# Kernel tuning notes

Hardware: AMD Instinct MI355X
Metric: run time of the kernel (lower is better)

Reference implementation:

```python
"""Hybrid decoder layer: parallel differential-attention and RG-LRU branches with sigmoid-gated merge, then a squared-ReLU MLP.

Input  x: (BATCH, SEQ, D_MODEL) float32.
Output  : (BATCH, SEQ, D_MODEL).
Per layer:
  h = RMSNorm(x)
  [q | k | v | x_rnn | g_rnn | gate_attn | gate_rnn] = h @ W_in   (single combined projection)
  A = differential attention (QK-norm, shared T5 relative bias, causal)
  R = GeLU(g_rnn) * RG-LRU(CausalConv4(x_rnn))
  x = x + (sigmoid(gate_attn) * (A @ P_attn) + sigmoid(gate_rnn) * (R @ P_rnn)) @ W_out
  x = x + relu(RMSNorm(x) @ W_up)^2 @ W_down
"""
import math
import jax, jax.numpy as jnp
from jax import lax
import numpy as np

D_MODEL = 1024
BATCH = 8
SEQ = 4096
DEPTH = 1

N_HEADS = 8
HEAD_DIM = 64
V_DIM = 2 * HEAD_DIM
QK_WIDTH = N_HEADS * 2 * HEAD_DIM
ATTN_WIDTH = N_HEADS * V_DIM
LRU_WIDTH = D_MODEL
LRU_BLOCKS = 8
LRU_BLOCK = LRU_WIDTH // LRU_BLOCKS
CONV_WIDTH = 4
LRU_C = 8.0
D_FF = 4 * D_MODEL
N_BUCKETS = 32
MAX_DISTANCE = 128
Q_BLOCK = 128
EPS = 1e-6
IN_WIDTH = 3 * QK_WIDTH // 2 * 0 + QK_WIDTH + QK_WIDTH + ATTN_WIDTH + 2 * LRU_WIDTH + 2 * D_MODEL


def rmsnorm(x, g):
    x32 = x.astype(jnp.float32)
    y = x32 * lax.rsqrt(jnp.mean(jnp.square(x32), axis=-1, keepdims=True) + EPS)
    return (y * g.astype(jnp.float32)).astype(x.dtype)


def rel_bucket(n):
    max_exact = N_BUCKETS // 2
    n = jnp.maximum(n, 0)
    nf = jnp.maximum(n, 1).astype(jnp.float32)
    large = max_exact + (jnp.log(nf / max_exact) / math.log(MAX_DISTANCE / max_exact)
                         * (N_BUCKETS - max_exact)).astype(jnp.int32)
    large = jnp.minimum(large, N_BUCKETS - 1)
    return jnp.where(n < max_exact, n, large)


def diff_attention(q, k, v, q_g, k_g, rel_bias, lam, subln_g, lambda_init):
    B, S = q.shape[0], q.shape[1]
    q = rmsnorm(q, q_g)
    k = rmsnorm(k, k_g)
    nb = S // Q_BLOCK
    qb = jnp.transpose(q.reshape(B, nb, Q_BLOCK, N_HEADS, 2, HEAD_DIM), (1, 0, 2, 3, 4, 5))
    k_pos = jnp.arange(S, dtype=jnp.int32)
    scale = HEAD_DIM ** -0.5
    bias_tab = rel_bias.astype(jnp.float32)

    def one_block(args):
        q_blk, blk = args
        q_pos = blk * Q_BLOCK + jnp.arange(Q_BLOCK, dtype=jnp.int32)
        rel = q_pos[:, None] - k_pos[None, :]
        bias = jnp.transpose(bias_tab[rel_bucket(rel)], (2, 0, 1))
        logits = jnp.einsum('bqhcd,bkhcd->bhcqk', q_blk, k).astype(jnp.float32) * scale
        logits = logits + bias[None, :, None]
        logits = jnp.where(rel >= 0, logits, -jnp.inf)
        p = jax.nn.softmax(logits, axis=-1)
        attn = p[:, :, 0] - lam * p[:, :, 1]
        return jnp.einsum('bhqk,bkhe->bqhe', attn.astype(v.dtype), v)

    out = lax.map(one_block, (qb, jnp.arange(nb, dtype=jnp.int32)))
    out = jnp.transpose(out, (1, 0, 2, 3, 4)).reshape(B, S, N_HEADS, V_DIM)
    out = rmsnorm(out, subln_g) * (1.0 - lambda_init)
    return out.reshape(B, S, ATTN_WIDTH)


def rg_lru_branch(xr, gr, conv_w, conv_b, w_a, b_a, w_x, b_x, lru_lambda):
    B, S, W = xr.shape
    gate = jax.nn.gelu(gr)
    xpad = jnp.pad(xr, ((0, 0), (CONV_WIDTH - 1, 0), (0, 0)))
    xc = conv_b
    for tap in range(CONV_WIDTH):
        xc = xc + xpad[:, tap:tap + S] * conv_w[tap]
    xblk = xc.reshape(B, S, LRU_BLOCKS, LRU_BLOCK)
    r = jax.nn.sigmoid(jnp.einsum('bsne,nef->bsnf', xblk, w_a) + b_a).reshape(B, S, W)
    i = jax.nn.sigmoid(jnp.einsum('bsne,nef->bsnf', xblk, w_x) + b_x).reshape(B, S, W)
    log_a = -LRU_C * r.astype(jnp.float32) * jax.nn.softplus(-lru_lambda.astype(jnp.float32))
    a = jnp.exp(log_a)
    mult = jnp.sqrt(-jnp.expm1(2.0 * log_a))
    b = mult * (i * xc).astype(jnp.float32)

    def combine(c1, c2):
        a1, b1 = c1
        a2, b2 = c2
        return a1 * a2, a2 * b1 + b2

    _, h = lax.associative_scan(combine, (a, b), axis=1)
    return (h.astype(xr.dtype)) * gate


def setup_inputs(seed: int = 0) -> dict:
    key = jax.random.key(seed)
    ks = jax.random.split(key, 24)
    f32 = jnp.float32
    nrm = lambda k, shape, scale: jax.random.normal(k, shape, f32) * scale
    gain = lambda k, shape: 1.0 + 0.05 * jax.random.normal(k, shape, f32)
    x = jax.random.normal(ks[0], (BATCH, SEQ, D_MODEL), f32)
    u = jax.random.uniform(ks[15], (DEPTH, LRU_WIDTH), f32, minval=0.9, maxval=0.999)
    a0 = u ** (1.0 / LRU_C)
    lru_lambda = jnp.log(a0) - jnp.log1p(-a0)
    return {
        'x': x,
        'norm_mix_g': gain(ks[1], (DEPTH, D_MODEL)),
        'w_in': nrm(ks[2], (DEPTH, D_MODEL, IN_WIDTH), D_MODEL ** -0.5),
        'q_norm_g': gain(ks[3], (DEPTH, HEAD_DIM)),
        'k_norm_g': gain(ks[4], (DEPTH, HEAD_DIM)),
        'lambda_q1': nrm(ks[5], (DEPTH, HEAD_DIM), 0.1),
        'lambda_k1': nrm(ks[6], (DEPTH, HEAD_DIM), 0.1),
        'lambda_q2': nrm(ks[7], (DEPTH, HEAD_DIM), 0.1),
        'lambda_k2': nrm(ks[8], (DEPTH, HEAD_DIM), 0.1),
        'subln_g': gain(ks[9], (DEPTH, V_DIM)),
        'conv_w': nrm(ks[10], (DEPTH, CONV_WIDTH, LRU_WIDTH), CONV_WIDTH ** -0.5),
        'conv_b': nrm(ks[11], (DEPTH, LRU_WIDTH), 0.02),
        'w_rg_a': nrm(ks[12], (DEPTH, LRU_BLOCKS, LRU_BLOCK, LRU_BLOCK), LRU_BLOCK ** -0.5),
        'b_rg_a': nrm(ks[13], (DEPTH, LRU_BLOCKS, LRU_BLOCK), 0.02),
        'w_rg_x': nrm(ks[14], (DEPTH, LRU_BLOCKS, LRU_BLOCK, LRU_BLOCK), LRU_BLOCK ** -0.5),
        'b_rg_x': nrm(ks[16], (DEPTH, LRU_BLOCKS, LRU_BLOCK), 0.02),
        'lru_lambda': lru_lambda,
        'w_proj_attn': nrm(ks[17], (DEPTH, ATTN_WIDTH, D_MODEL), ATTN_WIDTH ** -0.5),
        'w_proj_rnn': nrm(ks[18], (DEPTH, LRU_WIDTH, D_MODEL), LRU_WIDTH ** -0.5),
        'w_out': nrm(ks[19], (DEPTH, D_MODEL, D_MODEL), D_MODEL ** -0.5),
        'norm_mlp_g': gain(ks[20], (DEPTH, D_MODEL)),
        'w_up': nrm(ks[21], (DEPTH, D_MODEL, D_FF), D_MODEL ** -0.5),
        'w_down': nrm(ks[22], (DEPTH, D_FF, D_MODEL), D_FF ** -0.5),
        'rel_bias': nrm(ks[23], (N_BUCKETS, N_HEADS), 0.5),
    }


def reference(x, norm_mix_g, w_in, q_norm_g, k_norm_g, lambda_q1, lambda_k1, lambda_q2, lambda_k2,
              subln_g, conv_w, conv_b, w_rg_a, b_rg_a, w_rg_x, b_rg_x, lru_lambda,
              w_proj_attn, w_proj_rnn, w_out, norm_mlp_g, w_up, w_down, rel_bias):
    B, S, _ = x.shape
    offs = np.cumsum([QK_WIDTH, QK_WIDTH, ATTN_WIDTH, LRU_WIDTH, LRU_WIDTH, D_MODEL]).tolist()
    for l in range(DEPTH):
        lambda_init = 0.8 - 0.6 * math.exp(-0.3 * l)
        h = rmsnorm(x, norm_mix_g[l])
        proj = jnp.einsum('bsd,de->bse', h, w_in[l])
        q, k, v, xr, gr, g_attn, g_rnn = jnp.split(proj, offs, axis=-1)
        q = q.reshape(B, S, N_HEADS, 2, HEAD_DIM)
        k = k.reshape(B, S, N_HEADS, 2, HEAD_DIM)
        v = v.reshape(B, S, N_HEADS, V_DIM)
        lam = (jnp.exp(jnp.sum(lambda_q1[l].astype(jnp.float32) * lambda_k1[l].astype(jnp.float32)))
               - jnp.exp(jnp.sum(lambda_q2[l].astype(jnp.float32) * lambda_k2[l].astype(jnp.float32)))
               + lambda_init)
        attn_out = diff_attention(q, k, v, q_norm_g[l], k_norm_g[l], rel_bias, lam, subln_g[l], lambda_init)
        rnn_out = rg_lru_branch(xr, gr, conv_w[l], conv_b[l], w_rg_a[l], b_rg_a[l],
                                w_rg_x[l], b_rg_x[l], lru_lambda[l])
        y_attn = jnp.einsum('bse,ed->bsd', attn_out, w_proj_attn[l])
        y_rnn = jnp.einsum('bse,ed->bsd', rnn_out, w_proj_rnn[l])
        merged = jax.nn.sigmoid(g_attn) * y_attn + jax.nn.sigmoid(g_rnn) * y_rnn
        x = x + jnp.einsum('bsd,de->bse', merged, w_out[l])
        h2 = rmsnorm(x, norm_mlp_g[l])
        up = jnp.square(jax.nn.relu(jnp.einsum('bsd,df->bsf', h2, w_up[l])))
        x = x + jnp.einsum('bsf,fd->bsd', up, w_down[l])
    return x
```

## Files before the change

kernel.hip:

```cpp
#include <hip/hip_runtime.h>
#include <cstdio>
#include <cstdint>

constexpr int BATCH = 8, SEQ = 4096, DM = 1024, M = BATCH * SEQ, NH = 8, FF = 4096, NIN = 7168;
constexpr float EPS = 1e-6f;
constexpr float LOG2E = 1.4426950408889634f;
constexpr float C2 = 0.125f * LOG2E;
constexpr float LAMBDA_INIT = 0.2f;

namespace pg8 {
#define PG8_LAS __attribute__((address_space(3)))
typedef unsigned short bf16_t;
typedef short bf16x8 __attribute__((ext_vector_type(8)));
typedef float f32x4 __attribute__((ext_vector_type(4)));
typedef unsigned u32x4 __attribute__((ext_vector_type(4)));
typedef unsigned u32x2 __attribute__((ext_vector_type(2)));
constexpr int BM = 256, BK = 64, HALF = 128, HTB = HALF * BK * 2, STAGE_BYTES = 8 * HTB, NXCD = 8, WGM = 8;

__host__ __device__ __forceinline__ int lds_byte(int r, int c) { const int st = (r >> 4) * 2 + (c >> 5), rr = r & 15, cc = c & 31, ob = rr * 64 + cc * 2; return st * 1024 + (ob ^ (((ob >> 9) & 1) << 5)); }
__host__ __device__ __forceinline__ void stage_rc(int b, int& R, int& C) { const int st = b / 1024, sb = b % 1024, swz = sb ^ (((sb >> 9) & 1) << 5); R = (st >> 1) * 16 + swz / 64; C = (st & 1) * 32 + (swz % 64) / 2; }
__host__ __device__ __forceinline__ int perm32(int rho) { const int n = rho >> 4, i = rho & 15; return 8 * (i >> 2) + 4 * n + (i & 3); }

struct Unit { int pm, pn, z; };
struct Gemm { const bf16_t* A; const bf16_t* Bt; const bf16_t* A2; const bf16_t* Bt2; size_t abs, abs2; int M, N, K; };

struct StaticOrder {
    int nM, nN, nwg, G, c; bool rot = false;
    __host__ __device__ void init(int M_, int N_, int G_, int c_) { nM = M_ / BM; nN = N_ / BM; nwg = nM * nN; G = G_; c = c_; }
    __host__ __device__ bool next(int i, Unit& u) const {
        const long L = (long)i * G + c; if (L >= nwg) return false;
        int wgid = (int)L; { const int q = nwg / NXCD, r = nwg % NXCD, xcd = wgid % NXCD, off = wgid / NXCD; wgid = (xcd < r ? xcd * (q + 1) : r * (q + 1) + (xcd - r) * q) + off; }
        const int nig = WGM * nN, gid = wgid / nig, fm = gid * WGM, gsz = (nM - fm) < WGM ? (nM - fm) : WGM;
        u.pm = fm + ((wgid % nig) % gsz); u.pn = (wgid % nig) / gsz; u.z = 0;
        if (rot) { const int slot = u.pn & 3, t = u.pn >> 2; u.pn = ((t + 2 * slot) % 7) * 4 + slot; }
        return true;
    }
};
struct PairOrder {
    StaticOrder base;
    __host__ __device__ void init(int M_, int N_, int G_, int c_) { base.init(M_, N_, G_, c_); }
    __host__ __device__ bool next(int i, Unit& u) const { if (!base.next(i >> 1, u)) return false; u.z = i & 1; return true; }
};

__device__ __forceinline__ unsigned cvt_pk_bf16(float lo, float hi) { unsigned r; asm volatile("v_cvt_pk_bf16_f32 %0, %1, %2" : "=v"(r) : "v"(lo), "v"(hi)); return r; }
__device__ __forceinline__ float bf_lo(unsigned w) { return __uint_as_float(w << 16); }
__device__ __forceinline__ float bf_hi(unsigned w) { return __uint_as_float(w & 0xffff0000u); }
__device__ __forceinline__ float sigmoid_f(float x) { return __builtin_amdgcn_rcpf(1.0f + __builtin_amdgcn_exp2f(-LOG2E * x)); }
__device__ __forceinline__ float gelu_tanh_f(float x) { const float u = x * (1.0f + 0.044715f * x * x); return x * sigmoid_f(1.5957691216057308f * u); }


struct EpiIn {
    static constexpr bool PERM = true, KEEP = false;
    bf16_t* out0; size_t bse, sect_stride; const float* qg; const float* kg;
    __device__ __forceinline__ void operator()(f32x4 (&acc)[2][2][4][2], const Unit& u, int wr, int wc, int fr, int fq) const {
        const int type = u.pn >> 2, colt = (u.pn & 3) * BM;
        bf16_t* base = out0 + (size_t)(u.pm >> 4) * bse + (size_t)type * sect_stride;
        const int row0 = (u.pm & 15) * BM + wr * 64 + fr;
        if (type <= 1) {
            const float* g = type == 0 ? qg : kg; const float sc = type == 0 ? C2 : 1.0f;
            f32x4 gv[2][2];
#pragma unroll
            for (int bj = 0; bj < 2; ++bj)
#pragma unroll
                for (int n = 0; n < 2; ++n) gv[bj][n] = *(const f32x4*)(g + 32 * bj + 8 * fq + 4 * n) * sc;
            const int col0 = colt + 64 * wc + 8 * fq;
#pragma unroll
            for (int ai = 0; ai < 2; ++ai)
// ... 90 lines not shown
                    *(u32x4*)(rowp + bj * HALF) = w; }
                ss += __shfl_xor(ss, 16); ss += __shfl_xor(ss, 32);
                if (fq == 0) atomicAdd(rowsq + row, ss); } }
    }
};

struct EpiUp {
    static constexpr bool PERM = true, KEEP = false;
    const float* __restrict__ rowsq; bf16_t* __restrict__ out; size_t bse;
    mutable float rinv_c[2][4]; mutable int pm_c;
    __device__ __forceinline__ void operator()(f32x4 (&acc)[2][2][4][2], const Unit& u, int wr, int wc, int fr, int fq) const {
        const int row0 = u.pm * BM + wr * 64 + fr, col0 = u.pn * BM + wc * 32 + 8 * fq;
        if (u.pm != pm_c) {
            float rs[2][4];
#pragma unroll
            for (int ai = 0; ai < 2; ++ai)
#pragma unroll
                for (int m = 0; m < 4; ++m) rs[ai][m] = rowsq[row0 + ai * HALF + m * 16];
#pragma unroll
            for (int ai = 0; ai < 2; ++ai)
#pragma unroll
                for (int m = 0; m < 4; ++m) rinv_c[ai][m] = __builtin_amdgcn_rsqf(rs[ai][m] * (1.0f / DM) + EPS);
            pm_c = u.pm; }
#pragma unroll
        for (int ai = 0; ai < 2; ++ai)
#pragma unroll
            for (int m = 0; m < 4; ++m) { const int row = row0 + ai * HALF + m * 16; const float rinv = rinv_c[ai][m];
                bf16_t* rowp = out + (size_t)(u.pm >> 4) * bse + (size_t)(row & 4095) * FF + col0;
#pragma unroll
                for (int bj = 0; bj < 2; ++bj) { f32x4 v0 = acc[ai][bj][m][0] * rinv, v1 = acc[ai][bj][m][1] * rinv;
#pragma unroll
                    for (int i = 0; i < 4; ++i) { const float a = fmaxf(v0[i], 0.f), b = fmaxf(v1[i], 0.f); v0[i] = a * a; v1[i] = b * b; }
                    u32x4 w; w.x = cvt_pk_bf16(v0[0], v0[1]); w.y = cvt_pk_bf16(v0[2], v0[3]); w.z = cvt_pk_bf16(v1[0], v1[1]); w.w = cvt_pk_bf16(v1[2], v1[3]);
                    __builtin_nontemporal_store(w, (u32x4*)(rowp + bj * HALF)); } }
    }
};

struct EpiDown {
    static constexpr bool PERM = true, KEEP = false;
    const bf16_t* __restrict__ xn2; float* __restrict__ dst; size_t bse;
    __device__ __forceinline__ void operator()(f32x4 (&acc)[2][2][4][2], const Unit& u, int wr, int wc, int fr, int fq) const {
        const int row0 = u.pm * BM + wr * 64 + fr, col0 = u.pn * BM + wc * 32 + 8 * fq;
        u32x4 rv[2][4][2];
#pragma unroll
        for (int ai = 0; ai < 2; ++ai)
#pragma unroll
            for (int m = 0; m < 4; ++m)
#pragma unroll
                for (int bj = 0; bj < 2; ++bj) rv[ai][m][bj] = *(const u32x4*)(xn2 + (size_t)(u.pm >> 4) * bse + (size_t)((row0 + ai * HALF + m * 16) & 4095) * DM + col0 + bj * HALF);
#pragma unroll
        for (int ai = 0; ai < 2; ++ai)
#pragma unroll
            for (int m = 0; m < 4; ++m)
#pragma unroll
                for (int bj = 0; bj < 2; ++bj) { const u32x4 g = rv[ai][m][bj]; float* rowp = dst + (size_t)(row0 + ai * HALF + m * 16) * DM + col0 + bj * HALF;
                    const f32x4 r0 = (f32x4){bf_lo(g.x), bf_hi(g.x), bf_lo(g.y), bf_hi(g.y)}, r1 = (f32x4){bf_lo(g.z), bf_hi(g.z), bf_lo(g.w), bf_hi(g.w)};
                    *(f32x4*)(rowp) = r0 + acc[ai][bj][m][0]; *(f32x4*)(rowp + 4) = r1 + acc[ai][bj][m][1]; }
    }
};

template <class Epi, class Sched, bool ALIGN_EPI = false, bool SP2 = false>
__device__ __forceinline__ void gemm_phase(PG8_LAS unsigned char* lds, const Gemm g, const Sched& S, const Epi& E) {
    const int tid = threadIdx.x, wid = __builtin_amdgcn_readfirstlane(tid >> 6), lane = tid & 63, wr = wid >> 2, wc = wid & 3, fr = lane & 15, fq = lane >> 4;
    const int K = g.K, nt = K / BK;
    unsigned voffA[2], voffB[2];
#pragma unroll
    for (int i = 0; i < 2; ++i) { int R, C; stage_rc(tid * 16 + i * 8192, R, C); const int Rb = Epi::PERM ? ((R & ~31) + perm32(R & 31)) : R;
// ... 122 lines not shown
#define LAS __attribute__((address_space(3)))
typedef unsigned short bf16;
typedef unsigned v4u __attribute__((ext_vector_type(4)));
typedef unsigned v2u __attribute__((ext_vector_type(2)));
typedef float f32x4 __attribute__((ext_vector_type(4)));
typedef float f32x16 __attribute__((ext_vector_type(16)));
typedef short bf16x8 __attribute__((ext_vector_type(8)));
typedef short s16x4 __attribute__((ext_vector_type(4)));
typedef GAS unsigned gu32;
#define RLX_AGENT __ATOMIC_RELAXED, __HIP_MEMORY_SCOPE_AGENT
#define LDS_WAIT() asm volatile("s_waitcnt lgkmcnt(0)" ::: "memory")
#define VM_WAIT() asm volatile("s_waitcnt vmcnt(0)" ::: "memory")
typedef float f32x2_c __attribute__((ext_vector_type(2))); typedef __bf16 bf16x2_c __attribute__((ext_vector_type(2)));
__device__ __forceinline__ unsigned pk2(float lo, float hi) { f32x2_c v = {lo, hi}; bf16x2_c b = __builtin_convertvector(v, bf16x2_c); return __builtin_bit_cast(unsigned, b); }
__device__ __forceinline__ unsigned f2bf(float f) { return pk2(f, 0.f) & 0xffffu; }
__device__ __forceinline__ float bflo(unsigned w) { return __uint_as_float(w << 16); }
__device__ __forceinline__ float bfhi(unsigned w) { return __uint_as_float(w & 0xffff0000u); }

constexpr size_t MiB = 1u << 20;
constexpr size_t WS_CTL = 0, CTL_ZERO_BYTES = 2 * MiB;
constexpr size_t WS_ROWSQ = 512 * 1024;
constexpr size_t WS_WIN = 2 * MiB, WS_WPA = 16 * MiB, WS_WPR = 18 * MiB, WS_WOUT = 20 * MiB, WS_WUP = 22 * MiB, WS_WDN = 30 * MiB;
constexpr size_t WS_WGA = 38 * MiB, WS_WGX = WS_WGA + 256 * 1024;
constexpr size_t WS_B0 = 48 * MiB, BST = 56 * MiB, SEC = 8 * MiB;
constexpr size_t O_Q = 0, O_K = SEC, O_V = 2 * SEC, O_XR = 3 * SEC, O_GG = 4 * SEC, O_SGA = 5 * SEC, O_SGR = 6 * SEC;
constexpr size_t O_XN2 = O_Q;
constexpr size_t O_MERGED = O_SGR;
constexpr size_t O_UP = O_K;
constexpr size_t WS_END = WS_B0 + 8 * BST;
constexpr size_t DBS = 16 * MiB, DO_R = 8 * MiB;
constexpr int CW_BAR = 4096, CW_QBAR = 262144;

constexpr int RING_OFF = 0, RING_BYTES = 131072;
constexpr int LDSCTL_OFF = 160768, MISC_OFF = LDSCTL_OFF + 320;
constexpr int LDS_BYTES = 163840;

#define XB_TMO      128
#define XB_XCNT(j)  (256  + 64 * (j))
#define XB_XSUB(j)  (1280 + 64 * (j))
#define XB_XGEN(j)  (2304 + 64 * (j))
#define XB_TOP      3328
#define XB_TOPGEN   3392
#define XCD_BAR_WORDS 3456
#define XB_SPIN_CAP (1u << 18)
__device__ __forceinline__ unsigned xb_ld(unsigned* p)              { return __hip_atomic_load(p, __ATOMIC_RELAXED, __HIP_MEMORY_SCOPE_AGENT); }
__device__ __forceinline__ unsigned xb_add(unsigned* p, unsigned v) { return __hip_atomic_fetch_add(p, v, __ATOMIC_RELAXED, __HIP_MEMORY_SCOPE_AGENT); }
__device__ __forceinline__ unsigned xb_xcc_id() { return (unsigned)__builtin_amdgcn_s_getreg((3 << 11) | 20) & 0xFu; }
#define XB_SPIN(cond, bar) do { unsigned _sp = 0; while (cond) { __builtin_amdgcn_s_sleep(1); \
    if ((++_sp & 255u) == 0u) { if (xb_ld(&(bar)[XB_TMO])) break; if (_sp > XB_SPIN_CAP) { atomicAdd(&(bar)[XB_TMO], 1u); break; } } } } while (0)
struct XcdBarrier { unsigned* bar; unsigned x; volatile LAS unsigned* st; unsigned members; };
__device__ __forceinline__ XcdBarrier xcd_barrier_post(unsigned* bar, volatile LAS unsigned* st, unsigned members) {
    XcdBarrier b; b.bar = bar; b.x = xb_xcc_id(); b.st = st; b.members = members;
    if (threadIdx.x == 0) (void)xb_add(&bar[XB_XCNT(b.x)], 1u);
    return b;
}
__device__ __forceinline__ void xcd_barrier_complete(unsigned* bar, unsigned x, unsigned G, unsigned& nloc, unsigned& nx) {
    unsigned sum, cnt, mine, sp = 0u;
    for (;;) {
        sum = 0u; cnt = 0u; mine = 0u;
#pragma unroll
        for (unsigned j = 0; j < 16; ++j) { const unsigned c = xb_ld(&bar[XB_XCNT(j)]); sum += c; cnt += (c > 0u) ? 1u : 0u; mine = (j == x) ? c : mine; }
        if (sum == G) break;
        __builtin_amdgcn_s_sleep(1);
        if ((++sp & 255u) == 0u) { if (xb_ld(&bar[XB_TMO])) break; if (sp > XB_SPIN_CAP) { atomicAdd(&bar[XB_TMO], 1u); break; } }
    }
    nloc = mine > 0u ? mine : 1u; nx = cnt > 0u ? cnt : 1u;
}
// ... 176 lines not shown
#pragma unroll
            for (int sg = 0; sg < 2; ++sg) { float hh = pAe[sg] * cin + pHe[sg];
#pragma unroll
                for (int rg = 0; rg < 4; ++rg) { hh = pav[sg][rg] * hh + pbv[sg][rg];
                    *(LAS unsigned short*)(hl + (32 * rbw + 16 * sg + 4 * kq + rg) * HS + (cbw * 16 + f) * 2) = (unsigned short)f2bf(hh); }
                cin = pAt[sg] * cin + pHt[sg]; }
        }
        if (st < NST) {
            LAS float* sum = (LAS float*)(L + L_SUM + (st & 1) * 1024);
            f32x4_t gaa[2], gxx[2]; bf16x8 af[2][4];
#pragma unroll
            for (int sg = 0; sg < 2; ++sg) { gaa[sg] = (f32x4_t){0.f, 0.f, 0.f, 0.f}; gxx[sg] = (f32x4_t){0.f, 0.f, 0.f, 0.f};
#pragma unroll
                for (int ks = 0; ks < 4; ++ks) af[sg][ks] = *(const LAS bf16x8*)(img + (32 * rbw + 16 * sg + f) * XS + (ks * 32 + 8 * kq) * 2); }
#pragma unroll
            for (int ks = 0; ks < 4; ++ks)
#pragma unroll
                for (int sg = 0; sg < 2; ++sg) { gaa[sg] = __builtin_amdgcn_mfma_f32_16x16x32_bf16(af[sg][ks], Ba[ks], gaa[sg], 0, 0, 0); gxx[sg] = __builtin_amdgcn_mfma_f32_16x16x32_bf16(af[sg][ks], Bx[ks], gxx[sg], 0, 0, 0); }
#pragma unroll
            for (int sg = 0; sg < 2; ++sg) { const int row0 = 32 * rbw + 16 * sg;
                const f32x4_t ga = gaa[sg], gx = gxx[sg];
#pragma unroll
                for (int rg = 0; rg < 4; ++rg) {
                    const float xc = __uint_as_float((unsigned)(*(const LAS unsigned short*)(img + (row0 + 4 * kq + rg) * XS + cib * 2)) << 16);
                    const float r = __builtin_amdgcn_rcpf(1.0f + __builtin_amdgcn_exp2f(__builtin_fmaf(ga[rg], -LOG2E, nba)));
                    const float iv = __builtin_amdgcn_rcpf(1.0f + __builtin_amdgcn_exp2f(__builtin_fmaf(gx[rg], -LOG2E, nbx)));
                    const float a = __builtin_amdgcn_exp2f(r * k_a);
                    const float m1 = __builtin_fmaf(-a, a, 1.0f);
                    av[sg][rg] = a; bv[sg][rg] = __builtin_amdgcn_sqrtf(m1) * (iv * xc); }
                float A = av[sg][0], H = bv[sg][0];
#pragma unroll
                for (int j = 1; j < 4; ++j) { H = av[sg][j] * H + bv[sg][j]; A *= av[sg][j]; }
                { const auto pa = __builtin_amdgcn_permlane16_swap(__float_as_uint(A), __float_as_uint(A), false, false), ph = __builtin_amdgcn_permlane16_swap(__float_as_uint(H), __float_as_uint(H), false, false);
                  if (kq & 1) { const float A1 = __uint_as_float(pa[0]), H1 = __uint_as_float(ph[0]); H = A * H1 + H; A = A * A1; } }
                { const auto pa = __builtin_amdgcn_permlane16_swap(__float_as_uint(A), __float_as_uint(A), false, false), ph = __builtin_amdgcn_permlane16_swap(__float_as_uint(H), __float_as_uint(H), false, false);
                  const auto qa = __builtin_amdgcn_permlane32_swap(pa[1], pa[1], false, false), qh = __builtin_amdgcn_permlane32_swap(ph[1], ph[1], false, false);
                  if (kq >= 2) { const float A2 = __uint_as_float(qa[0]), H2 = __uint_as_float(qh[0]); H = A * H2 + H; A = A * A2; } }
                { const auto pa = __builtin_amdgcn_permlane16_swap(__float_as_uint(A), __float_as_uint(A), false, false), ph = __builtin_amdgcn_permlane16_swap(__float_as_uint(H), __float_as_uint(H), false, false);
                  const auto qa = __builtin_amdgcn_permlane32_swap(pa[1], pa[1], false, false), qh = __builtin_amdgcn_permlane32_swap(ph[1], ph[1], false, false);
                  At[sg] = __uint_as_float(qa[1]); Ht[sg] = __uint_as_float(qh[1]);
                  Ae[sg] = (kq & 1) ? __uint_as_float(pa[0]) : __uint_as_float(qa[0]); He[sg] = (kq & 1) ? __uint_as_float(ph[0]) : __uint_as_float(qh[0]);
                  if (kq == 0) { Ae[sg] = 1.f; He[sg] = 0.f; } } }
            if (kq == 0) { sum[((cbw * 4 + rbw) * 16 + f) * 2] = At[1] * At[0]; sum[((cbw * 4 + rbw) * 16 + f) * 2 + 1] = At[1] * Ht[0] + Ht[1]; }
        }
#pragma unroll
        for (int sg = 0; sg < 2; ++sg) { pAe[sg] = Ae[sg]; pHe[sg] = He[sg]; pAt[sg] = At[sg]; pHt[sg] = Ht[sg];
#pragma unroll
            for (int rg = 0; rg < 4; ++rg) { pav[sg][rg] = av[sg][rg]; pbv[sg][rg] = bv[sg][rg]; } }
        gv2 = gv1; gv1 = gv0;
    }
#undef LRU_LOAD
    LDS_WAIT(); __builtin_amdgcn_s_barrier(); asm volatile("" ::: "memory");
}
__device__ __forceinline__ void phase(Frame& F) { for (int it = F.vcu; it < NITEMS; it += F.G) item(F, it); }
}

namespace att {
constexpr int SLOTK = 8192, SLOTV = 16384;
constexpr int L_K = 0, L_V = 4 * SLOTK, L_STG = L_V + 3 * SLOTV, L_WS = L_STG + 8 * 8192, L_TAB = L_WS + 8 * 256, TABN = 704, TREL = 447, L_END = L_TAB + 4 * TABN * 4;
static_assert(L_END <= LDSCTL_OFF, "attention lds");
typedef LAS const char* lds_cptr;
typedef short v4i16_t __attribute__((ext_vector_type(4)));
typedef float f32x2_t __attribute__((ext_vector_type(2))); typedef __bf16 bf16x2_t __attribute__((ext_vector_type(2)));
#define SBAR() __builtin_amdgcn_sched_barrier(0)
#define PIN(x) asm volatile("" : "+v"(x))
#define MF(a, b, c) __builtin_amdgcn_mfma_f32_32x32x16_bf16(a, b, c, 0, 0, 0)
#define WAIT_BAR(N) asm volatile("s_waitcnt vmcnt(" #N ") lgkmcnt(0)\n\ts_barrier" ::: "memory")
__device__ __forceinline__ int crow(int r, int hi) { return (r & 3) + 8 * (r >> 2) + 4 * hi; }
__device__ __forceinline__ void glds16(const void* gsrc, unsigned lds_dst) { unsigned keep;
    asm volatile("s_mov_b32 %0, m0\n\ts_mov_b32 m0, %2\n\ts_nop 0\n\tglobal_load_lds_dwordx4 %1, off\n\ts_mov_b32 m0, %0" : "=&s"(keep) : "v"(gsrc), "s"(lds_dst) : "memory"); }
__device__ __forceinline__ unsigned cvtpk_s(float lo, float hi) { f32x2_t v = {lo, hi}; bf16x2_t b = __builtin_convertvector(v, bf16x2_t); return __builtin_bit_cast(unsigned, b); }
__device__ __forceinline__ void kload2(bf16x8* kf, lds_cptr kp, int d0) { kf[2 * d0] = *(const LAS bf16x8*)(kp + d0 * 2048); kf[2 * d0 + 1] = *(const LAS bf16x8*)(kp + d0 * 2048 + 512); }
__device__ __forceinline__ s16x4 vtr(lds_cptr p) { return __builtin_bit_cast(s16x4, __builtin_amdgcn_ds_read_tr16_b64_v4i16((LAS v4i16_t*)p)); }
__device__ __forceinline__ int bucket_of(int n) {
    if (n < 16) return n;
    int bk = 16;
    bk += (n >= 19); bk += (n >= 21); bk += (n >= 24); bk += (n >= 27); bk += (n >= 31); bk += (n >= 35); bk += (n >= 40); bk += (n >= 46);
    bk += (n >= 52); bk += (n >= 59); bk += (n >= 67); bk += (n >= 77); bk += (n >= 87); bk += (n >= 99); bk += (n >= 113);
    return bk;
}
__device__ __forceinline__ void bias_init(f32x16& p0, f32x16& p1, const LAS char* bp) {
    typedef float f32x4_t __attribute__((ext_vector_type(4)));
    const f32x4_t a0 = *(const LAS f32x4_t*)(bp), a1 = *(const LAS f32x4_t*)(bp + 32), a2 = *(const LAS f32x4_t*)(bp + 64), a3 = *(const LAS f32x4_t*)(bp + 96);
    const f32x4_t b0 = *(const LAS f32x4_t*)(bp + 128), b1 = *(const LAS f32x4_t*)(bp + 160), b2 = *(const LAS f32x4_t*)(bp + 192), b3 = *(const LAS f32x4_t*)(bp + 224);
    p0 = (f32x16){a0[0], a0[1], a0[2], a0[3], a1[0], a1[1], a1[2], a1[3], a2[0], a2[1], a2[2], a2[3], a3[0], a3[1], a3[2], a3[3]};
    p1 = (f32x16){b0[0], b0[1], b0[2], b0[3], b1[0], b1[1], b1[2], b1[3], b2[0], b2[1], b2[2], b2[3], b3[0], b3[1], b3[2], b3[3]};
}
__device__ __forceinline__ void pv(f32x16* o, int vb, bf16x8 pa0, bf16x8 pa1, bf16x8 pa2, bf16x8 pa3) {
#pragma unroll
    for (int d0 = 0; d0 < 4; ++d0) { s16x4 lo[4], hi[4];
#pragma unroll
        for (int ks = 0; ks < 4; ++ks) {
// ... 9 lines not shown
struct PassSrc { const bf16* ksrc; const bf16* vsrc; const bf16* qw; };
__device__ __forceinline__ PassSrc pass_src(int b, int h, int qb, int c, const bf16* Q, const bf16* K, const bf16* V, int lane, int wid) {
    const size_t bb = (size_t)b * (BST / 2); PassSrc p;
    p.ksrc = K + bb + h * 128 + c * 64 + (long)lane * DM + wid * 8;
    p.vsrc = V + bb + h * 128 + (long)(16 * (wid & 3) + (lane >> 2)) * DM + (wid >> 2) * 32 + (lane & 3) * 8;
    p.qw = Q + bb + (long)(qb * 256 + wid * 32 + (lane & 31)) * DM + h * 128 + c * 64 + (lane >> 5) * 8;
    return p;
}
#define ATT_DMA_K(src, t) glds16((src) + (long)(t) * 64 * DM, (unsigned)__builtin_amdgcn_readfirstlane(kdst + ((t) & 3) * SLOTK))
#define ATT_DMA_V(src, t, voff) do { glds16((src) + (long)(t) * 64 * DM, (unsigned)__builtin_amdgcn_readfirstlane(vdst + (voff))); \
                                     glds16((src) + (long)(t) * 64 * DM + 64, (unsigned)__builtin_amdgcn_readfirstlane(vdst + (voff) + 8192)); } while (0)

__device__ __forceinline__ void apass(int b, int h, int qb, int c, bool first, bool has_next, const PassSrc nx, const bf16* K, const bf16* V, bf16* O, LAS unsigned char* lds, float lam,
                                      const float* rel_bias, const float* subln_g, bf16x8 (&qr)[4], int& sl_prev, int& sl_cur, int& sl_next) {
    const int tid = threadIdx.x, lane = tid & 63, r32 = lane & 31, hi = lane >> 5; const int wid = __builtin_amdgcn_readfirstlane(tid >> 6);
    const int q0 = qb * 256, NT = 4 * qb + 4;
    const unsigned lds0 = (unsigned)(uintptr_t)lds;
    LAS float* wsf = (LAS float*)(lds + L_WS) + wid * 64;
    LAS float* tab = (LAS float*)(lds + L_TAB);
    LAS unsigned short* stg = (LAS unsigned short*)(lds + L_STG) + wid * 4096;
    const int qpos = q0 + wid * 32 + r32;
    const int vb0 = (int)(lds0 + L_V) + ((lane >> 4) & 1) * 32 + (lane & 3) * 8 + (4 * hi + ((lane & 15) >> 2)) * 64;
    const lds_cptr vp0 = (lds_cptr)(lds + L_V) + ((lane >> 4) & 1) * 32 + (lane & 3) * 8 + (4 * hi + ((lane & 15) >> 2)) * 64;
    const lds_cptr kp0 = (lds_cptr)(lds + L_K) + hi * 1024 + r32 * 16;
    const f32x16 ZERO = f32x16{};
    const unsigned kdst = lds0 + L_K + wid * 1024, vdst = lds0 + L_V + wid * 1024;
#define ROT() do { sl_prev = sl_cur; sl_cur = sl_next; sl_next = (sl_next == 2 * SLOTV) ? 0 : sl_next + SLOTV; } while (0)
    if (!first) ROT();
    if (c == 0) {
        const float b31 = rel_bias[31 * NH + h];
        for (int j = tid; j < TABN; j += 512) { const int rel = TREL - j;
            const float v = rel < 0 ? -INFINITY : (rel < 113 ? (rel_bias[bucket_of(rel) * NH + h] - b31) * LOG2E : 0.f);
#pragma unroll
            for (int cc = 0; cc < 4; ++cc) if (j - cc >= 0) tab[cc * TABN + j - cc] = v; }
        asm volatile("s_waitcnt lgkmcnt(0)\n\ts_barrier" ::: "memory"); }
    const int cpy = (3 - qpos) & 3;
    const LAS char* tabl = (const LAS char*)tab + cpy * (TABN * 4) + 4 * (TREL - qpos + 4 * hi - cpy);
    {
        const PassSrc cu = pass_src(b, h, qb, c, nullptr, K, V, lane, wid);
        const bf16* ksrc = cu.ksrc; const bf16* vsrc = cu.vsrc;
#define DMA_K(t) ATT_DMA_K(ksrc, t)
#define DMA_V(t, voff) ATT_DMA_V(vsrc, t, voff)
        f32x16 o[4];
#pragma unroll
        for (int d0 = 0; d0 < 4; ++d0) o[d0] = f32x16{};
        float l_reg = 0.f;
        f32x16 pA0, pA1, pB0, pB1; bf16x8 kf[8]; s16x4 vlo[3], vhi[3]; v4u pw0, pw1, pw2, pw3;
#define EX(v) __builtin_amdgcn_exp2f(v)
#define PKW(P, i) cvtpk_s(P[i], P[(i) + 1])
#pragma unroll
        for (int d0 = 0; d0 < 4; ++d0) kload2(kf, kp0, d0);
        if (NT <= 6) { bias_init(pA0, pA1, tabl); pA0 = MF(kf[0], qr[0], pA0); pA1 = MF(kf[1], qr[0], pA1); }
        else { pA0 = MF(kf[0], qr[0], ZERO); pA1 = MF(kf[1], qr[0], ZERO); }
        pA0 = MF(kf[2], qr[1], pA0); pA1 = MF(kf[3], qr[1], pA1);
        pA0 = MF(kf[4], qr[2], pA0); pA1 = MF(kf[5], qr[2], pA1); pA0 = MF(kf[6], qr[3], pA0); pA1 = MF(kf[7], qr[3], pA1);
#pragma unroll
        for (int r = 0; r < 16; ++r) { pA0[r] = EX(pA0[r]); pA1[r] = EX(pA1[r]); }
        asm volatile("s_waitcnt lgkmcnt(0)\n\ts_barrier" ::: "memory");
        DMA_K(3); DMA_V(1, sl_next); ROT();
        kload2(kf, kp0 + SLOTK, 0); kload2(kf, kp0 + SLOTK, 1);
#define PAF(k) __builtin_bit_cast(bf16x8, pw##k)
#define VFR(i) (bf16x8){vlo[(i) % 3][0], vlo[(i) % 3][1], vlo[(i) % 3][2], vlo[(i) % 3][3], vhi[(i) % 3][0], vhi[(i) % 3][1], vhi[(i) % 3][2], vhi[(i) % 3][3]}
#define VRD(i) do { vlo[(i) % 3] = vtr(vp_ + (((i) & 3) * 4096 + ((i) >> 2) * 1024)); vhi[(i) % 3] = vtr(vp_ + (((i) & 3) * 4096 + ((i) >> 2) * 1024 + 512)); } while (0)
#define KRD(G, d0) do { if (G) { kload2(kf, knx_, d0); } } while (0)
#define GAPA(MFX, a0, a1, a2, a3, W0, W1, PW) do { MFX; sacc += a0; sacc += a1; sacc += a2; sacc += a3; W0; W1; PIN(PW); PIN(sacc); SBAR(); } while (0)
#define GAPB(MFX, X, i) do { MFX; X[i] = EX(X[i]); X[(i) + 1] = EX(X[(i) + 1]); PIN(X); SBAR(); } while (0)
#define STEP(C0, C1, P0, P1, t, BANDF, GK, GV, GL) do { SBAR(); \
    const lds_cptr vp_ = vp0 + sl_prev; const lds_cptr kcu_ = kp0 + ((t) & 3) * SLOTK; const lds_cptr knx_ = kp0 + (((t) + 1) & 3) * SLOTK; \
    if (BANDF) { bias_init(C0, C1, tabl + (t) * 256); } \
    kload2(kf, kcu_, 2); kload2(kf, kcu_, 3); \
// ... 5 lines not shown
    GAPA(C0 = MF(kf[2], qr[1], C0),   P0[10], P0[11], P0[12], P0[13], pw1[0] = PKW(P0, 8),  pw1[1] = PKW(P0, 10), pw1); \
    GAPA(C1 = MF(kf[3], qr[1], C1),   P0[14], P0[15], P1[0], P1[1],   pw1[2] = PKW(P0, 12), pw1[3] = PKW(P0, 14), pw1); \
    GAPA(C0 = MF(kf[4], qr[2], C0),   P1[2], P1[3], P1[4], P1[5],     pw2[0] = PKW(P1, 0),  pw2[1] = PKW(P1, 2),  pw2); \
    GAPA(C1 = MF(kf[5], qr[2], C1),   P1[6], P1[7], P1[8], P1[9],     pw2[2] = PKW(P1, 4),  pw2[3] = PKW(P1, 6),  pw2); \
    VRD(0); SBAR(); GAPA(C0 = MF(kf[6], qr[3], C0), P1[10], P1[11], P1[12], P1[13], pw3[0] = PKW(P1, 8),  pw3[1] = PKW(P1, 10), pw3); \
    VRD(1); SBAR(); GAPA(C1 = MF(kf[7], qr[3], C1), P1[14], P1[15], 0.f, 0.f,       pw3[2] = PKW(P1, 12), pw3[3] = PKW(P1, 14), pw3); \
    l_reg += sacc; \
    if (GK) DMA_K((t) + 3); if (GV) DMA_V((t) + 1, sl_next); \
    SBAR(); \
    VRD(2);              SBAR(); GAPB(o[0] = MF(PAF(0), VFR(0),  o[0]), C0, 0); \
    VRD(3);              SBAR(); GAPB(o[1] = MF(PAF(0), VFR(1),  o[1]), C0, 2); \
    VRD(4);              SBAR(); GAPB(o[2] = MF(PAF(0), VFR(2),  o[2]), C0, 4); \
    VRD(5);              SBAR(); GAPB(o[3] = MF(PAF(0), VFR(3),  o[3]), C0, 6); \
    VRD(6);              SBAR(); GAPB(o[0] = MF(PAF(1), VFR(4),  o[0]), C0, 8); \
    VRD(7);  KRD(GL, 0); SBAR(); GAPB(o[1] = MF(PAF(1), VFR(5),  o[1]), C0, 10); \
    VRD(8);              SBAR(); GAPB(o[2] = MF(PAF(1), VFR(6),  o[2]), C0, 12); \
    VRD(9);              SBAR(); GAPB(o[3] = MF(PAF(1), VFR(7),  o[3]), C0, 14); \
    VRD(10);             SBAR(); GAPB(o[0] = MF(PAF(2), VFR(8),  o[0]), C1, 0); \
    VRD(11);             SBAR(); GAPB(o[1] = MF(PAF(2), VFR(9),  o[1]), C1, 2); \
    VRD(12);             SBAR(); GAPB(o[2] = MF(PAF(2), VFR(10), o[2]), C1, 4); \
    VRD(13); KRD(GL, 1); SBAR(); GAPB(o[3] = MF(PAF(2), VFR(11), o[3]), C1, 6); \
    VRD(14);             SBAR(); GAPB(o[0] = MF(PAF(3), VFR(12), o[0]), C1, 8); \
    VRD(15);             SBAR(); GAPB(o[1] = MF(PAF(3), VFR(13), o[1]), C1, 10); \
                                 GAPB(o[2] = MF(PAF(3), VFR(14), o[2]), C1, 12); \
                                 GAPB(o[3] = MF(PAF(3), VFR(15), o[3]), C1, 14); \
    } while (0)
        int t = 1;
        for (; t + 7 < NT; t += 2) {
            STEP(pB0, pB1, pA0, pA1, t, false, true, true, true);     WAIT_BAR(3); ROT();
            STEP(pA0, pA1, pB0, pB1, t + 1, false, true, true, true); WAIT_BAR(3); ROT();
        }
#define ENDW(tt) do { if ((tt) + 3 < NT) { WAIT_BAR(3); } else if ((tt) + 2 < NT) { WAIT_BAR(2); } else { WAIT_BAR(0); } } while (0)
        for (; t + 1 < NT; t += 2) {
            STEP(pB0, pB1, pA0, pA1, t, true, (t + 3 < NT), (t + 1 < NT), (t + 1 < NT));     ENDW(t);     ROT();
            STEP(pA0, pA1, pB0, pB1, t + 1, true, (t + 4 < NT), (t + 2 < NT), (t + 2 < NT)); ENDW(t + 1); ROT();
        }
        if (has_next) { ATT_DMA_K(nx.ksrc, 0); ATT_DMA_V(nx.vsrc, 0, sl_next); ATT_DMA_K(nx.ksrc, 1); ATT_DMA_K(nx.ksrc, 2); }
        STEP(pB0, pB1, pA0, pA1, NT - 1, true, false, false, false);
        { float sacc = pB0[0] + pB0[1];
#pragma unroll
          for (int r = 2; r < 16; ++r) sacc += pB0[r];
#pragma unroll
          for (int r = 0; r < 16; ++r) sacc += pB1[r];
          l_reg += sacc;
          pw0 = (v4u){PKW(pB0, 0), PKW(pB0, 2), PKW(pB0, 4), PKW(pB0, 6)}; pw1 = (v4u){PKW(pB0, 8), PKW(pB0, 10), PKW(pB0, 12), PKW(pB0, 14)};
          pw2 = (v4u){PKW(pB1, 0), PKW(pB1, 2), PKW(pB1, 4), PKW(pB1, 6)}; pw3 = (v4u){PKW(pB1, 8), PKW(pB1, 10), PKW(pB1, 12), PKW(pB1, 14)};
          SBAR(); pv(o, vb0 + sl_cur, PAF(0), PAF(1), PAF(2), PAF(3)); }
#undef GAPA
#undef GAPB
        if (has_next) {
#pragma unroll
            for (int d0 = 0; d0 < 4; ++d0) qr[d0] = *reinterpret_cast<const bf16x8*>(nx.qw + d0 * 16);
        }
#undef DMA_K
#undef DMA_V
#undef EX
#undef PKW
#undef PAF
#undef VFR
#undef VRD
#undef KRD
#undef STEP
#undef ENDW
        { auto rr = __builtin_amdgcn_permlane32_swap(__float_as_uint(l_reg), __float_as_uint(l_reg), false, false); l_reg = __uint_as_float(rr[0]) + __uint_as_float(rr[1]); }
        int le = lane; asm volatile("" : "+v"(le));
        const int r32e = le & 31, hie = le >> 5;
        if (hie == 0) wsf[32 + r32e] = __builtin_amdgcn_rcpf(l_reg);
// ... 108 lines not shown
    }
#define GRID_BAR() do { if (N_LAUNCHES != PER_PHASE) xcd_barrier(bar); } while (0)
#define GROUP_BAR() do { if (N_LAUNCHES != PER_PHASE) { if (grouped) xcd_barrier(gbar); else xcd_barrier(bar); } } while (0)
#define QUAD_BAR() do { if (N_LAUNCHES != PER_PHASE) { if (grouped) xcd_barrier(qbar); else xcd_barrier(bar); } } while (0)
    const int lo = args.ph_lo, hi = args.ph_hi;
#define IN(k) (lo <= (k) && (k) < hi)
#define BOTH(k) (IN(k) && IN((k) + 1))
    unsigned char* ws = args.ws;
    const bf16* XN = (const bf16*)F.out; const bf16* AO = (const bf16*)F.out; const bf16* R = (const bf16*)((const unsigned char*)F.out + DO_R);
    unsigned char* wb = ws + WS_B0;

    if (IN(0)) { p0_prologue(F); if (BOTH(0)) GRID_BAR(); }

    if (IN(1)) {
        pg8::Gemm g{XN, (const bf16*)(ws + WS_WIN), nullptr, nullptr, DBS, 0, M, NIN, DM}; pg8::StaticOrder S; S.init(M, NIN, F.G, (int)blockIdx.x); S.rot = true;
        pg8::EpiIn E{(bf16*)(wb + O_Q), BST / 2, SEC / 2, F.in[3], F.in[4]};
        pg8::gemm_phase<pg8::EpiIn, pg8::StaticOrder, PG8_ALIGN, PG8_SP2>(F.lds + RING_OFF, g, S, E);
        if (IN(3)) GROUP_BAR();
    }
    if (IN(3)) { lru::phase(F); att::phase(F); if (IN(4)) GROUP_BAR(); }
    if (IN(4)) {
        pg8::Gemm g{AO, (const bf16*)(ws + WS_WPA), R, (const bf16*)(ws + WS_WPR), DBS, DBS, M, DM, DM}; pg8::PairOrder S; S.init(M, DM, F.G, (int)blockIdx.x);
        pg8::EpiMerge E{(const bf16*)(wb + O_SGA), (const bf16*)(wb + O_SGR), (bf16*)(wb + O_MERGED), BST / 2};
        pg8::gemm_phase<pg8::EpiMerge, pg8::PairOrder, PG8_ALIGN, PG8_SP2>(F.lds + RING_OFF, g, S, E);
        if (BOTH(4)) GROUP_BAR();
    }
    if (IN(5)) {
        pg8::Gemm g{(const bf16*)(wb + O_MERGED), (const bf16*)(ws + WS_WOUT), nullptr, nullptr, BST, 0, M, DM, DM}; pg8::StaticOrder S; S.init(M, DM, F.G, (int)blockIdx.x);
        pg8::EpiX1 E{F.in[0], (bf16*)(wb + O_XN2), (float*)(ws + WS_ROWSQ), BST / 2};
        pg8::gemm_phase<pg8::EpiX1, pg8::StaticOrder, PG8_ALIGN, PG8_SP2>(F.lds + RING_OFF, g, S, E);
        if (BOTH(5)) QUAD_BAR();
    }
    if (IN(6)) {
        pg8::Gemm g{(const bf16*)(wb + O_XN2), (const bf16*)(ws + WS_WUP), nullptr, nullptr, BST, 0, M, FF, DM}; pg8::StaticOrder S; S.init(M, FF, F.G, (int)blockIdx.x);
        pg8::EpiUp E{(const float*)(ws + WS_ROWSQ), (bf16*)(wb + O_UP), BST / 2, {{0.f, 0.f, 0.f, 0.f}, {0.f, 0.f, 0.f, 0.f}}, -1};
        pg8::gemm_phase<pg8::EpiUp, pg8::StaticOrder, PG8_ALIGN, PG8_SP2>(F.lds + RING_OFF, g, S, E);
        if (BOTH(6)) QUAD_BAR();
    }
    if (IN(7)) {
        pg8::Gemm g{(const bf16*)(wb + O_UP), (const bf16*)(ws + WS_WDN), nullptr, nullptr, BST, 0, M, DM, FF}; pg8::StaticOrder S; S.init(M, DM, F.G, (int)blockIdx.x);
        pg8::EpiDown E{(const bf16*)(wb + O_XN2), F.out, BST / 2};
        pg8::gemm_phase<pg8::EpiDown, pg8::StaticOrder, PG8_ALIGN, PG8_SP2>(F.lds + RING_OFF, g, S, E);
    }
#undef GROUP_BAR
#undef QUAD_BAR
#undef IN
#undef BOTH
#undef GRID_BAR
}

extern "C" void kernel_launch(void* const* d_in, const int* in_sizes, int n_in, void* d_out, int out_size, void* d_ws, size_t ws_size, hipStream_t stream) {
    static int grid = 0;
    if (grid == 0) {
        if (n_in != 24 || in_sizes[0] != M * DM || out_size != M * DM || ws_size < WS_END) {
            fprintf(stderr, "kernel_launch: unexpected shapes: n_in %d in0 %d out %d ws %zu (need %zu)\n", n_in, n_in > 0 ? in_sizes[0] : -1, out_size, ws_size, (size_t)WS_END); grid = -1; return; }
        int dev = 0, cus = 0, per_cu = 0;
        if (hipGetDevice(&dev) != hipSuccess || hipDeviceGetAttribute(&cus, hipDeviceAttributeMultiprocessorCount, dev) != hipSuccess) { grid = -1; return; }
        if (hipFuncSetAttribute((const void*)fwd_kernel, hipFuncAttributeMaxDynamicSharedMemorySize, LDS_BYTES) != hipSuccess) { fprintf(stderr, "kernel_launch: hipFuncSetAttribute failed\n"); grid = -1; return; }
        if (hipOccupancyMaxActiveBlocksPerMultiprocessor(&per_cu, (const void*)fwd_kernel, NWAVES * 64, LDS_BYTES) != hipSuccess || per_cu < 1) {
            fprintf(stderr, "kernel_launch: occupancy query reports %d workgroups per CU\n", per_cu); per_cu = 1; }
        (void)hipGetLastError();
        grid = cus;
    }
    if (grid < 0) return;
    if (hipMemsetAsync((char*)d_ws + WS_CTL, 0, CTL_ZERO_BYTES, stream) != hipSuccess) { fprintf(stderr, "kernel_launch: memset failed\n"); return; }
    Args a{};
    for (int i = 0; i < 24; ++i) a.in[i] = (const float*)d_in[i];
// ... 9 lines not shown
```

Baseline: 1.618 ms.

## Retune LRU scan, attention LDS table stride, up-proj tile order and stores

The in-wave RG-LRU scan combine now does one round of permlane16/permlane32 swaps and composes all four partial segments directly, replacing three dependent exchange rounds. The attention bias table gets a padded stride to avoid LDS bank conflicts, and one attention step disables a flag at a specific tile index. The up-projection GEMM turns on a generalized column-rotation tile order, and its epilogue switches from nontemporal to regular stores. The aim is to cut scan latency, LDS conflicts and cache/channel contention, at the cost of a slightly larger LDS footprint and changed cache behavior for the up output.

Result: no change. 1.599 ms (-1.2%).

```diff
diff --git a/kernel.hip b/kernel.hip
--- a/kernel.hip
+++ b/kernel.hip
@@ -32,7 +32,7 @@
         int wgid = (int)L; { const int q = nwg / NXCD, r = nwg % NXCD, xcd = wgid % NXCD, off = wgid / NXCD; wgid = (xcd < r ? xcd * (q + 1) : r * (q + 1) + (xcd - r) * q) + off; }
         const int nig = WGM * nN, gid = wgid / nig, fm = gid * WGM, gsz = (nM - fm) < WGM ? (nM - fm) : WGM;
         u.pm = fm + ((wgid % nig) % gsz); u.pn = (wgid % nig) / gsz; u.z = 0;
-        if (rot) { const int slot = u.pn & 3, t = u.pn >> 2; u.pn = ((t + 2 * slot) % 7) * 4 + slot; }
+        if (rot) { const int slot = u.pn & 3, t = u.pn >> 2; u.pn = ((t + slot) % (nN >> 2)) * 4 + slot; }
         return true;
     }
 };
@@ -189,7 +189,7 @@
 #pragma unroll
                     for (int i = 0; i < 4; ++i) { const float a = fmaxf(v0[i], 0.f), b = fmaxf(v1[i], 0.f); v0[i] = a * a; v1[i] = b * b; }
                     u32x4 w; w.x = cvt_pk_bf16(v0[0], v0[1]); w.y = cvt_pk_bf16(v0[2], v0[3]); w.z = cvt_pk_bf16(v1[0], v1[1]); w.w = cvt_pk_bf16(v1[2], v1[3]);
-                    __builtin_nontemporal_store(w, (u32x4*)(rowp + bj * HALF)); } }
+                    *(u32x4*)(rowp + bj * HALF) = w; } }
     }
 };
 
@@ -378,7 +378,7 @@
 constexpr int CW_BAR = 4096, CW_QBAR = 262144;
 
 constexpr int RING_OFF = 0, RING_BYTES = 131072;
-constexpr int LDSCTL_OFF = 160768, MISC_OFF = LDSCTL_OFF + 320;
+constexpr int LDSCTL_OFF = 161024, MISC_OFF = LDSCTL_OFF + 320;
 constexpr int LDS_BYTES = 163840;
 
 #define XB_TMO      128
@@ -621,15 +621,13 @@
 #pragma unroll
                 for (int j = 1; j < 4; ++j) { H = av[sg][j] * H + bv[sg][j]; A *= av[sg][j]; }
                 { const auto pa = __builtin_amdgcn_permlane16_swap(__float_as_uint(A), __float_as_uint(A), false, false), ph = __builtin_amdgcn_permlane16_swap(__float_as_uint(H), __float_as_uint(H), false, false);
-                  if (kq & 1) { const float A1 = __uint_as_float(pa[0]), H1 = __uint_as_float(ph[0]); H = A * H1 + H; A = A * A1; } }
-                { const auto pa = __builtin_amdgcn_permlane16_swap(__float_as_uint(A), __float_as_uint(A), false, false), ph = __builtin_amdgcn_permlane16_swap(__float_as_uint(H), __float_as_uint(H), false, false);
-                  const auto qa = __builtin_amdgcn_permlane32_swap(pa[1], pa[1], false, false), qh = __builtin_amdgcn_permlane32_swap(ph[1], ph[1], false, false);
-                  if (kq >= 2) { const float A2 = __uint_as_float(qa[0]), H2 = __uint_as_float(qh[0]); H = A * H2 + H; A = A * A2; } }
-                { const auto pa = __builtin_amdgcn_permlane16_swap(__float_as_uint(A), __float_as_uint(A), false, false), ph = __builtin_amdgcn_permlane16_swap(__float_as_uint(H), __float_as_uint(H), false, false);
-                  const auto qa = __builtin_amdgcn_permlane32_swap(pa[1], pa[1], false, false), qh = __builtin_amdgcn_permlane32_swap(ph[1], ph[1], false, false);
-                  At[sg] = __uint_as_float(qa[1]); Ht[sg] = __uint_as_float(qh[1]);
-                  Ae[sg] = (kq & 1) ? __uint_as_float(pa[0]) : __uint_as_float(qa[0]); He[sg] = (kq & 1) ? __uint_as_float(ph[0]) : __uint_as_float(qh[0]);
-                  if (kq == 0) { Ae[sg] = 1.f; He[sg] = 0.f; } } }
+                  const auto qa0 = __builtin_amdgcn_permlane32_swap(pa[0], pa[0], false, false), qa1 = __builtin_amdgcn_permlane32_swap(pa[1], pa[1], false, false);
+                  const auto qh0 = __builtin_amdgcn_permlane32_swap(ph[0], ph[0], false, false), qh1 = __builtin_amdgcn_permlane32_swap(ph[1], ph[1], false, false);
+                  const float A0 = __uint_as_float(qa0[0]), A2 = __uint_as_float(qa0[1]), A1 = __uint_as_float(qa1[0]), A3 = __uint_as_float(qa1[1]);
+                  const float H0 = __uint_as_float(qh0[0]), H2 = __uint_as_float(qh0[1]), H1 = __uint_as_float(qh1[0]), H3 = __uint_as_float(qh1[1]);
+                  const float A01 = A1 * A0, H01 = A1 * H0 + H1, A012 = A2 * A01, H012 = A2 * H01 + H2;
+                  At[sg] = A3 * A012; Ht[sg] = A3 * H012 + H3;
+                  Ae[sg] = kq == 0 ? 1.f : kq == 1 ? A0 : kq == 2 ? A01 : A012; He[sg] = kq == 0 ? 0.f : kq == 1 ? H0 : kq == 2 ? H01 : H012; } }
             if (kq == 0) { sum[((cbw * 4 + rbw) * 16 + f) * 2] = At[1] * At[0]; sum[((cbw * 4 + rbw) * 16 + f) * 2 + 1] = At[1] * Ht[0] + Ht[1]; }
         }
 #pragma unroll
@@ -646,7 +644,7 @@
 
 namespace att {
 constexpr int SLOTK = 8192, SLOTV = 16384;
-constexpr int L_K = 0, L_V = 4 * SLOTK, L_STG = L_V + 3 * SLOTV, L_WS = L_STG + 8 * 8192, L_TAB = L_WS + 8 * 256, TABN = 704, TREL = 447, L_END = L_TAB + 4 * TABN * 4;
+constexpr int L_K = 0, L_V = 4 * SLOTK, L_STG = L_V + 3 * SLOTV, L_WS = L_STG + 8 * 8192, L_TAB = L_WS + 8 * 256, TABN = 704, TSTR = 720, TREL = 447, L_END = L_TAB + 4 * TSTR * 4;
 static_assert(L_END <= LDSCTL_OFF, "attention lds");
 typedef LAS const char* lds_cptr;
 typedef short v4i16_t __attribute__((ext_vector_type(4)));
@@ -722,10 +720,10 @@
         for (int j = tid; j < TABN; j += 512) { const int rel = TREL - j;
             const float v = rel < 0 ? -INFINITY : (rel < 113 ? (rel_bias[bucket_of(rel) * NH + h] - b31) * LOG2E : 0.f);
 #pragma unroll
-            for (int cc = 0; cc < 4; ++cc) if (j - cc >= 0) tab[cc * TABN + j - cc] = v; }
+            for (int cc = 0; cc < 4; ++cc) if (j - cc >= 0) tab[cc * TSTR + j - cc] = v; }
         asm volatile("s_waitcnt lgkmcnt(0)\n\ts_barrier" ::: "memory"); }
     const int cpy = (3 - qpos) & 3;
-    const LAS char* tabl = (const LAS char*)tab + cpy * (TABN * 4) + 4 * (TREL - qpos + 4 * hi - cpy);
+    const LAS char* tabl = (const LAS char*)tab + cpy * (TSTR * 4) + 4 * (TREL - qpos + 4 * hi - cpy);
     {
         const PassSrc cu = pass_src(b, h, qb, c, nullptr, K, V, lane, wid);
         const bf16* ksrc = cu.ksrc; const bf16* vsrc = cu.vsrc;
@@ -797,7 +795,7 @@
         }
 #define ENDW(tt) do { if ((tt) + 3 < NT) { WAIT_BAR(3); } else if ((tt) + 2 < NT) { WAIT_BAR(2); } else { WAIT_BAR(0); } } while (0)
         for (; t + 1 < NT; t += 2) {
-            STEP(pB0, pB1, pA0, pA1, t, true, (t + 3 < NT), (t + 1 < NT), (t + 1 < NT));     ENDW(t);     ROT();
+            STEP(pB0, pB1, pA0, pA1, t, (t != NT - 7), (t + 3 < NT), (t + 1 < NT), (t + 1 < NT));     ENDW(t);     ROT();
             STEP(pA0, pA1, pB0, pB1, t + 1, true, (t + 4 < NT), (t + 2 < NT), (t + 2 < NT)); ENDW(t + 1); ROT();
         }
         if (has_next) { ATT_DMA_K(nx.ksrc, 0); ATT_DMA_V(nx.vsrc, 0, sl_next); ATT_DMA_K(nx.ksrc, 1); ATT_DMA_K(nx.ksrc, 2); }
@@ -972,7 +970,7 @@
         if (BOTH(5)) QUAD_BAR();
     }
     if (IN(6)) {
-        pg8::Gemm g{(const bf16*)(wb + O_XN2), (const bf16*)(ws + WS_WUP), nullptr, nullptr, BST, 0, M, FF, DM}; pg8::StaticOrder S; S.init(M, FF, F.G, (int)blockIdx.x);
+        pg8::Gemm g{(const bf16*)(wb + O_XN2), (const bf16*)(ws + WS_WUP), nullptr, nullptr, BST, 0, M, FF, DM}; pg8::StaticOrder S; S.init(M, FF, F.G, (int)blockIdx.x); S.rot = true;
         pg8::EpiUp E{(const float*)(ws + WS_ROWSQ), (bf16*)(wb + O_UP), BST / 2, {{0.f, 0.f, 0.f, 0.f}, {0.f, 0.f, 0.f, 0.f}}, -1};
         pg8::gemm_phase<pg8::EpiUp, pg8::StaticOrder, PG8_ALIGN, PG8_SP2>(F.lds + RING_OFF, g, S, E);
         if (BOTH(6)) QUAD_BAR();
```
